# Kernel tuning notes

Hardware: AMD Instinct MI355X
Metric: run time of the kernel (lower is better)

Reference implementation:

```python
"""Hybrid bidirectional encoder trunk of DEPTH adaLN-conditioned, pre-RMSNorm residual layers.
Even layers: HGRN2 bidirectional gated linear recurrence (mixer A) in parallel with 2-D
neighbourhood attention over the token grid (mixer B), as head groups of one combined projection.
Odd layers: dilated sliding-window attention with ALiBi (mixer C, three dilation groups combined by
softmax denominators) in parallel with a multi-scale centred pooling mixer (mixer D).
Every layer is followed by a gated ConvFFN channel mixer; one final RMSNorm.
Inputs: x (BATCH, SEQ, D_MODEL) float32, c (BATCH, D_MODEL) float32, plus parameters.
Output: (BATCH, SEQ, D_MODEL).
"""
import jax, jax.numpy as jnp
from jax import lax

D_MODEL = 1024
BATCH = 8
SEQ = 4096
DEPTH = 4

GRID_W = 64
RMS_EPS = 1e-6
LB_FLOOR = 1e-12
MASK_VALUE = -1e30
A_DK = 128
A_DV = A_DK
A_WIDTH = D_MODEL // 2
A_HEADS = A_WIDTH // A_DK
HGRN_CHUNK = 32
B_DH = 64
B_WIDTH = D_MODEL - A_WIDTH
B_HEADS = B_WIDTH // B_DH
NA_KR = 8
NA_KC = 16
C_CONFIGS = ((128, 1), (512, 4), (2048, 16))
C_GROUPS = len(C_CONFIGS)
C_DH = 64
C_WIDTH = D_MODEL // 2
C_HPG = C_WIDTH // C_DH
ATTN_BLOCK = 128
POOL_WINDOWS = (2, 4, 8, 16)
POOL_CH = D_MODEL - C_WIDTH
POOL_GC = POOL_CH // len(POOL_WINDOWS)
D_FF = ((8 * D_MODEL // 3 + 255) // 256) * 256
FFN_CONV = 3
EVEN_IN = 5 * A_WIDTH + 3 * B_WIDTH
ODD_IN = 3 * C_GROUPS * C_WIDTH + POOL_CH
MIX_W = D_MODEL
N_EVEN = (DEPTH + 1) // 2
N_ODD = DEPTH // 2


F32 = jnp.float32


def _rmsnorm(x, g):
    xf = x.astype(F32)
    y = xf * lax.rsqrt(jnp.mean(xf * xf, axis=-1, keepdims=True) + RMS_EPS)
    return (y * g.astype(F32)).astype(x.dtype)


def _alibi_slopes(n):
    return jnp.exp2(-8.0 * jnp.arange(1, n + 1, dtype=F32) / n)


def _gla_scan(q, k, v, log_f):
    B, H, T, DK = q.shape
    DV = v.shape[-1]
    n = T // HGRN_CHUNK

    def chunks(a):
        return jnp.moveaxis(a.reshape(B, H, n, HGRN_CHUNK, a.shape[-1]), 2, 0)

    tril = jnp.tril(jnp.ones((HGRN_CHUNK, HGRN_CHUNK), dtype=bool))[:, :, None]

    def step(S, inp):
        qc, kc, vc, lfc = inp
        b = jnp.cumsum(lfc, axis=2)
        b_last = b[:, :, -1:, :]
        diff = b[:, :, :, None, :] - b[:, :, None, :, :]
        decay = jnp.where(tril, jnp.exp(jnp.where(tril, diff, 0.0)), 0.0)
        att = jnp.einsum('bhck,bhsk,bhcsk->bhcs', qc, kc, decay)
        o = jnp.einsum('bhcs,bhsv->bhcv', att, vc) + jnp.einsum('bhck,bhkv->bhcv', qc * jnp.exp(b), S)
        S = jnp.exp(b_last[:, :, 0, :, None]) * S + jnp.einsum('bhsk,bhsv->bhkv', kc * jnp.exp(b_last - b), vc)
        return S, o

    S0 = jnp.zeros((B, H, DK, DV), F32)
    _, o = lax.scan(step, S0, (chunks(q), chunks(k), chunks(v), chunks(log_f)))
    return jnp.moveaxis(o, 0, 2).reshape(B, H, T, DV)


def _hgrn2(z, lb, norm_g):
    B, T, _ = z.shape
    q, f_fwd, f_bwd, i, g = jnp.split(z.astype(F32), 5, axis=-1)

    def heads(a):
        return a.reshape(B, T, A_HEADS, -1).transpose(0, 2, 1, 3)

    q = heads(jax.nn.silu(q))
    v = heads(i)
    lb = lb.astype(F32).reshape(A_HEADS, 1, A_DK)
    log_lb = jnp.log(jnp.maximum(lb, LB_FLOOR))
    log_1m_lb = jnp.log1p(-lb)

    def gates(fz):
        fz = heads(fz)
        log_f = jnp.logaddexp(log_lb, log_1m_lb + jax.nn.log_sigmoid(fz))
        k = (1.0 - lb) * jax.nn.sigmoid(-fz)
        return k, log_f

    k_f, lf_f = gates(f_fwd)
    k_b, lf_b = gates(f_bwd)
    o_fwd = _gla_scan(q, k_f, v, lf_f)
    flip = lambda a: jnp.flip(a, axis=2)
    o_bwd = flip(_gla_scan(flip(q), flip(k_b), flip(v), flip(lf_b)))
    o = o_fwd + o_bwd
    o = o * lax.rsqrt(jnp.mean(o * o, axis=-1, keepdims=True) + RMS_EPS) * norm_g.astype(F32)
    return o.transpose(0, 2, 1, 3).reshape(B, T, A_WIDTH) * jax.nn.silu(g)


def _neighbourhood_attention(q, k, v, rpb):
    B, T, H, DH = q.shape
    rows = T // GRID_W
    kr = min(NA_KR, rows)
    grid = lambda a: a.astype(F32).reshape(B, rows, GRID_W, H, DH)
    qg, kg, vg = grid(q), grid(k), grid(v)
    col = jnp.arange(GRID_W)
    col_idx = jnp.clip(col - NA_KC // 2, 0, GRID_W - NA_KC)[:, None] + jnp.arange(NA_KC)[None, :]
    rpb_col = rpb.astype(F32)[:, :, col_idx - col[:, None] + NA_KC - 1]
    scale = DH ** -0.5

    def row_block(args):
        r, q_row = args
        rs = jnp.clip(r - kr // 2, 0, rows - kr)
        k_win = lax.dynamic_slice_in_dim(kg, rs, kr, axis=1)[:, :, col_idx]
        v_win = lax.dynamic_slice_in_dim(vg, rs, kr, axis=1)[:, :, col_idx]
        bias = rpb_col[:, rs + jnp.arange(kr) - r + NA_KR - 1]
        s = jnp.einsum('bchd,bicjhd->bhcij', q_row, k_win) * scale + jnp.transpose(bias, (0, 2, 1, 3))[None]
        p = jax.nn.softmax(s.reshape(B, H, GRID_W, kr * NA_KC), axis=-1).reshape(s.shape)
        return jnp.einsum('bhcij,bicjhd->bchd', p, v_win)

    o = lax.map(row_block, (jnp.arange(rows), jnp.moveaxis(qg, 1, 0)))
    return jnp.moveaxis(o, 0, 1).reshape(B, T, H * DH)


def _dilated_attention(q, k, v, slopes):
    B, T = q.shape[:2]
    scale = C_DH ** -0.5

    def block(t0):
        pos = t0 + jnp.arange(ATTN_BLOCK)
        q_blk = lax.dynamic_slice_in_dim(q, t0, ATTN_BLOCK, axis=1).astype(F32)
        outs, lses = [], []
        for g, (window, dil) in enumerate(C_CONFIGS):
            per_side = window // 2 // dil
            offs = dil * jnp.arange(-per_side, per_side + 1)
            idx = pos[:, None] + offs[None, :]
            valid = (idx >= 0) & (idx < T)
            idx = jnp.clip(idx, 0, T - 1)
            k_sel = k[:, idx, g].astype(F32)
            v_sel = v[:, idx, g].astype(F32)
            s = jnp.einsum('bqhd,bqjhd->bhqj', q_blk[:, :, g], k_sel) * scale
            s = s - slopes[g][:, None, None] * jnp.abs(offs).astype(F32)
            s = jnp.where(valid, s, MASK_VALUE)
            m = jnp.max(s, axis=-1, keepdims=True)
            p = jnp.exp(s - m)
            den = jnp.sum(p, axis=-1, keepdims=True)
            outs.append(jnp.einsum('bhqj,bqjhd->bhqd', p / den, v_sel))
            lses.append(m + jnp.log(den))
        w = jax.nn.softmax(jnp.stack(lses), axis=0)
        o = jnp.sum(w * jnp.stack(outs), axis=0)
        return jnp.transpose(o, (0, 2, 1, 3))

    o = lax.map(block, jnp.arange(T // ATTN_BLOCK) * ATTN_BLOCK)
    return jnp.moveaxis(o, 0, 1).reshape(B, T, C_HPG * C_DH)


def _multiscale_pool(u, w_groups, scale):
    B, T, _ = u.shape
    uf = u.astype(F32)
    cs = jnp.concatenate([jnp.zeros((B, 1, POOL_CH), F32), jnp.cumsum(uf, axis=1)], axis=1)
    t = jnp.arange(T)
    outs = []
    for g, w in enumerate(POOL_WINDOWS):
        lo = jnp.clip(t - w // 2, 0, T)
        hi = jnp.clip(t + w - w // 2, 0, T)
        sl = slice(g * POOL_GC, (g + 1) * POOL_GC)
        mean = (cs[:, hi, sl] - cs[:, lo, sl]) / (hi - lo).astype(F32)[None, :, None]
        outs.append(jnp.einsum('btc,cd->btd', mean - uf[:, :, sl], w_groups[g].astype(F32)))
    return (jnp.concatenate(outs, axis=-1) * scale.astype(F32)).astype(u.dtype)


def _conv_ffn(h, w_up, conv_w, conv_b, w_down):
    T = h.shape[1]
    gate, val = jnp.split(h @ w_up, 2, axis=-1)
    gp = jnp.pad(gate, ((0, 0), (FFN_CONV // 2, FFN_CONV // 2), (0, 0)))
    gate = conv_b + sum(gp[:, j:j + T] * conv_w[j] for j in range(FFN_CONV))
    return (jax.nn.silu(gate) * val) @ w_down


def setup_inputs(seed: int = 0) -> dict:
    key = jax.random.key(seed)
    ks = jax.random.split(key, 20)
    nrm = lambda k, shape, s=1.0: s * jax.random.normal(k, shape, F32)
    return {
        'x': nrm(ks[0], (BATCH, SEQ, D_MODEL)),
        'c': nrm(ks[1], (BATCH, D_MODEL)),
        'ada_w': nrm(ks[2], (DEPTH, D_MODEL, 6 * D_MODEL), 0.5 * D_MODEL ** -0.5),
        'ada_b': nrm(ks[3], (DEPTH, 6 * D_MODEL), 0.02),
        'norm_mix_g': 1.0 + nrm(ks[4], (DEPTH, D_MODEL), 0.1),
        'norm_ffn_g': 1.0 + nrm(ks[5], (DEPTH, D_MODEL), 0.1),
        'even_w_in': nrm(ks[6], (N_EVEN, D_MODEL, EVEN_IN), D_MODEL ** -0.5),
        'even_w_out': nrm(ks[7], (N_EVEN, MIX_W, D_MODEL), MIX_W ** -0.5),
        'hgrn_lb_logits': nrm(ks[8], (N_EVEN, A_WIDTH)),
        'hgrn_norm_g': 1.0 + nrm(ks[9], (N_EVEN, A_DV), 0.1),
        'na_rpb': nrm(ks[10], (N_EVEN, B_HEADS, 2 * NA_KR - 1, 2 * NA_KC - 1), 0.1),
        'odd_w_in': nrm(ks[11], (N_ODD, D_MODEL, ODD_IN), D_MODEL ** -0.5),
        'odd_w_out': nrm(ks[12], (N_ODD, MIX_W, D_MODEL), MIX_W ** -0.5),
        'pool_w': nrm(ks[13], (N_ODD, len(POOL_WINDOWS), POOL_GC, POOL_GC), POOL_GC ** -0.5),
        'pool_scale': 1.0 + nrm(ks[14], (N_ODD, POOL_CH), 0.1),
        'ffn_w_up': nrm(ks[15], (DEPTH, D_MODEL, 2 * D_FF), D_MODEL ** -0.5),
        'ffn_conv_w': nrm(ks[16], (DEPTH, FFN_CONV, D_FF), FFN_CONV ** -0.5),
        'ffn_conv_b': nrm(ks[17], (DEPTH, D_FF), 0.02),
        'ffn_w_down': nrm(ks[18], (DEPTH, D_FF, D_MODEL), D_FF ** -0.5),
        'final_norm_g': 1.0 + nrm(ks[19], (D_MODEL,), 0.1),
    }


def reference(x, c, ada_w, ada_b, norm_mix_g, norm_ffn_g, even_w_in, even_w_out, hgrn_lb_logits, hgrn_norm_g, na_rpb, odd_w_in, odd_w_out, pool_w, pool_scale, ffn_w_up, ffn_conv_w, ffn_conv_b, ffn_w_down, final_norm_g):
    B, T, _ = x.shape
    lb_soft = jax.nn.softmax(hgrn_lb_logits.astype(F32), axis=0)
    lower_bounds = jnp.cumsum(lb_soft, axis=0) - lb_soft[0]
    slopes = _alibi_slopes(C_GROUPS * C_HPG).reshape(C_GROUPS, C_HPG)
    c_act = jax.nn.silu(c)
    n_c = 3 * C_GROUPS * C_WIDTH
    for l in range(DEPTH):
        mod = c_act @ ada_w[l] + ada_b[l]
        sh1, sc1, g1, sh2, sc2, g2 = jnp.split(mod[:, None, :], 6, axis=-1)
        h = _rmsnorm(x, norm_mix_g[l]) * (1.0 + sc1) + sh1
        if l % 2 == 0:
            e = l // 2
            z = h @ even_w_in[e]
            o_a = _hgrn2(z[..., :5 * A_WIDTH], lower_bounds[e], hgrn_norm_g[e])
            q_b, k_b, v_b = jnp.split(z[..., 5 * A_WIDTH:], 3, axis=-1)
            shape_b = (B, T, B_HEADS, B_DH)
            o_b = _neighbourhood_attention(q_b.reshape(shape_b), k_b.reshape(shape_b), v_b.reshape(shape_b), na_rpb[e])
            mixed = jnp.concatenate([o_a.astype(h.dtype), o_b.astype(h.dtype)], axis=-1) @ even_w_out[e]
        else:
            o_i = l // 2
            z = h @ odd_w_in[o_i]
            q_c, k_c, v_c = jnp.split(z[..., :n_c], 3, axis=-1)
            shape_c = (B, T, C_GROUPS, C_HPG, C_DH)
            o_c = _dilated_attention(q_c.reshape(shape_c), k_c.reshape(shape_c), v_c.reshape(shape_c), slopes)
            o_d = _multiscale_pool(z[..., n_c:], pool_w[o_i], pool_scale[o_i])
            mixed = jnp.concatenate([o_c.astype(h.dtype), o_d], axis=-1) @ odd_w_out[o_i]
        x = x + g1 * mixed
        h = _rmsnorm(x, norm_ffn_g[l]) * (1.0 + sc2) + sh2
        x = x + g2 * _conv_ffn(h, ffn_w_up[l], ffn_conv_w[l], ffn_conv_b[l], ffn_w_down[l])
    return _rmsnorm(x, final_norm_g)
```

## Files before the change

kernel.hip:

```cpp
#include <hip/hip_runtime.h>
#include <hip/hip_cooperative_groups.h>
#include <cstdio>
#include <cstdint>
namespace cg = cooperative_groups;

#define LAS __attribute__((address_space(3)))
typedef unsigned short bf16_t;
typedef short bf16x8 __attribute__((ext_vector_type(8)));
typedef float f32x4 __attribute__((ext_vector_type(4)));
typedef float f32x2 __attribute__((ext_vector_type(2)));
typedef unsigned u32x4 __attribute__((ext_vector_type(4)));
typedef unsigned u32x2 __attribute__((ext_vector_type(2)));

constexpr int NB = 8, SEQ = 4096, DM = 1024, MTOK = NB * SEQ, DFF = 2816, DEPTH = 4;
constexpr int ZAW = 2560;
constexpr float RMS_EPS = 1e-6f;
constexpr float NEG_BIG = -1e30f;
constexpr float LOG2E = 1.4426950408889634f;

constexpr size_t SZ_MOD = (size_t)DEPTH * NB * 6 * DM * 4;
constexpr size_t OFF_MOD = 0;
constexpr size_t OFF_LB = OFF_MOD + SZ_MOD;
constexpr size_t OFF_PRM = OFF_LB + 4096;
constexpr size_t OFF_BAR = OFF_PRM + 4096;
constexpr size_t OFF_WIN = OFF_BAR + 16384;
constexpr size_t OFF_WOUT = OFF_WIN + (size_t)5120 * 1024 * 2;
constexpr size_t OFF_WUP = OFF_WOUT + (size_t)1024 * 1024 * 2;
constexpr size_t OFF_WDN = OFF_WUP + (size_t)5632 * 1024 * 2;
constexpr size_t SZ_WSET = OFF_WDN + (size_t)1024 * 2816 * 2 - OFF_WIN;
constexpr size_t OFF_HB = OFF_WIN + 3 * SZ_WSET;
constexpr size_t OFF_ZB = OFF_HB + (size_t)MTOK * DM * 2;
constexpr size_t SZ_ZB = (size_t)MTOK * 5632 * 2;
constexpr size_t WS_END = OFF_ZB + SZ_ZB;
constexpr size_t ZE_ZA = 0;
constexpr size_t ZE_QN = ZE_ZA + (size_t)MTOK * ZAW * 2;
constexpr size_t ZE_KN = ZE_QN + (size_t)MTOK * 512 * 2;
constexpr size_t ZE_VN = ZE_KN + (size_t)MTOK * 512 * 2;
constexpr size_t ZE_OF = ZE_VN + (size_t)MTOK * 512 * 2;
constexpr size_t ZE_OB = ZE_OF + (size_t)MTOK * 512 * 2;
static_assert(ZE_OB + (size_t)MTOK * 512 * 2 <= SZ_ZB, "even layout");
constexpr size_t ZO_QC = 0;
constexpr size_t ZO_KC = ZO_QC + (size_t)MTOK * 1536 * 2;
constexpr size_t ZO_VC = ZO_KC + (size_t)MTOK * 1536 * 2;
constexpr size_t ZO_PU = ZO_VC + (size_t)MTOK * 1536 * 2;
static_assert(ZO_PU + (size_t)MTOK * 512 * 2 <= SZ_ZB, "odd layout");

constexpr size_t ZF_U = 0;
constexpr size_t ZF_HG = ZF_U + (size_t)MTOK * DFF * 2;
constexpr size_t ZF_HV = ZF_HG + (size_t)512 * 4 * DFF * 4;
static_assert(ZF_HV + (size_t)512 * 2 * DFF * 4 <= SZ_ZB, "ffn layout");

struct Params {
    const float *x, *c, *ada_w, *ada_b, *nmg, *nfg, *ewin, *ewout, *lblog, *hng, *rpb, *owin, *owout, *poolw, *pools, *wup, *convw, *convb, *wdn, *fng;
    float* out; unsigned char* ws;
};

__device__ __forceinline__ int obid() { int t = blockIdx.x; asm volatile("" : "+s"(t)); return t; }
__device__ __forceinline__ int otid() { int t = threadIdx.x; asm volatile("" : "+v"(t)); return t; }
typedef __bf16 bf16x2_t __attribute__((ext_vector_type(2)));
#define GAS __attribute__((address_space(1)))
template <class T> __device__ __forceinline__ T gld(const void* p) { return *(const GAS T*)p; }
template <class T> __device__ __forceinline__ void gst(void* p, T v) { *(GAS T*)p = v; }
template <class T> __device__ __forceinline__ T gld_nt(const void* p) { return __builtin_nontemporal_load((const GAS T*)p); }
__device__ __forceinline__ float shx(float v, int m) { return __int_as_float(__builtin_amdgcn_ds_bpermute((otid() ^ m) << 2, __float_as_int(v))); }
__device__ __forceinline__ unsigned pk2(float lo, float hi) { f32x2 v = {lo, hi}; bf16x2_t b = __builtin_convertvector(v, bf16x2_t); return __builtin_bit_cast(unsigned, b); }
__device__ __forceinline__ float bf_lo(unsigned u) { return __uint_as_float(u << 16); }
__device__ __forceinline__ float bf_hi(unsigned u) { return __uint_as_float(u & 0xffff0000u); }
__device__ __forceinline__ float sigmoidf_(float v) { return __builtin_amdgcn_rcpf(1.0f + __expf(-v)); }
__device__ __forceinline__ float siluf_(float v) { return v * __builtin_amdgcn_rcpf(1.0f + __expf(-v)); }
__device__ __forceinline__ f32x4 mfma16(bf16x8 a, bf16x8 b, f32x4 c) { return __builtin_amdgcn_mfma_f32_16x16x32_bf16(a, b, c, 0, 0, 0); }
__device__ __forceinline__ bf16x8 mk8(u32x2 lo, u32x2 hi) { u32x4 t; t.x = lo.x; t.y = lo.y; t.z = hi.x; t.w = hi.y; return __builtin_bit_cast(bf16x8, t); }
__device__ __forceinline__ bf16x8 mk8u(unsigned a, unsigned b, unsigned c, unsigned d) { u32x4 t; t.x = a; t.y = b; t.z = c; t.w = d; return __builtin_bit_cast(bf16x8, t); }
__device__ __forceinline__ void unpack8(u32x4 r, float (&v)[8]) { v[0] = bf_lo(r.x); v[1] = bf_hi(r.x); v[2] = bf_lo(r.y); v[3] = bf_hi(r.y); v[4] = bf_lo(r.z); v[5] = bf_hi(r.z); v[6] = bf_lo(r.w); v[7] = bf_hi(r.w); }
__device__ __forceinline__ u32x4 pack8(const float (&v)[8]) { u32x4 o; o.x = pk2(v[0], v[1]); o.y = pk2(v[2], v[3]); o.z = pk2(v[4], v[5]); o.w = pk2(v[6], v[7]); return o; }

namespace pg8 {
constexpr int BM = 256, BK = 64, HALF = 128, HTB = HALF * BK * 2, STAGE_BYTES = 8 * HTB, NXCD = 8, WGM = 8;
__host__ __device__ __forceinline__ int lds_byte(int r, int c) { const int st = (r >> 4) * 2 + (c >> 5), rr = r & 15, cc = c & 31, ob = rr * 64 + cc * 2; return st * 1024 + (ob ^ (((ob >> 9) & 1) << 5)); }
__host__ __device__ __forceinline__ void stage_rc(int b, int& R, int& C) { const int st = b / 1024, sb = b % 1024, swz = sb ^ (((sb >> 9) & 1) << 5); R = (st >> 1) * 16 + swz / 64; C = (st & 1) * 32 + (swz % 64) / 2; }
__host__ __device__ __forceinline__ int perm32(int rho) { const int n = rho >> 4, i = rho & 15; return 8 * (i >> 2) + 4 * n + (i & 3); }

struct Unit { int pm, pn; };
struct Gemm { const bf16_t* A; const bf16_t* Bt; int M, N, K, lda, ldb; };

struct StaticOrder {
    int nM, nN, nwg, G, c;
    __device__ void init(int M, int N, int G_, int c_) { nM = M / BM; nN = N / BM; nwg = nM * nN; G = G_; c = c_; }
    __device__ bool next(int i, Unit& u) const {
        const int L = i * G + c; if (L >= nwg) return false;
        int wgid = L; { const int q = nwg / NXCD, r = nwg % NXCD, xcd = wgid % NXCD, off = wgid / NXCD; wgid = (xcd < r ? xcd * (q + 1) : r * (q + 1) + (xcd - r) * q) + off; }
        const int nig = WGM * nN, gid = wgid / nig, fm = gid * WGM, gsz = (nM - fm) < WGM ? (nM - fm) : WGM;
        u.pm = fm + ((wgid % nig) % gsz); u.pn = (wgid % nig) / gsz; return true;
    }
};

template <class Epi>
__device__ __forceinline__ void gemm_phase(LAS unsigned char* lds, const Gemm g, const StaticOrder& S, const Epi& E) {
    const int tid = otid(), wid = __builtin_amdgcn_readfirstlane(tid >> 6), lane = tid & 63, wr = wid >> 2, wc = wid & 3, fr = lane & 15, fq = lane >> 4;
    const int K = g.K, nt = K / BK;
    unsigned voffA[2], voffB[2];
#pragma unroll
    for (int i = 0; i < 2; ++i) { int R, C; stage_rc(tid * 16 + i * 8192, R, C); const int Rb = Epi::PERM ? ((R & ~31) + perm32(R & 31)) : R;
        voffA[i] = (unsigned)(R * g.lda + C) * 2u; voffB[i] = (unsigned)(Rb * g.ldb + C) * 2u; }
    const size_t kstep = (size_t)(BK * 2);
    const size_t hstepA = (size_t)HALF * g.lda * 2, hstepB = (size_t)HALF * g.ldb * 2;
    const size_t tstepA = 2 * hstepA, tstepB = 2 * hstepB;
    const unsigned ldsw = (unsigned)wid * 1024u;
    const int aoff = lds_byte(wr * 64 + fr, fq * 8), boff = lds_byte(wc * 32 + fr, fq * 8);
#define PG8_SA(b, h) (((b) * 2 + (h)) * HTB)
#define PG8_SB(b, h) ((4 + (b) * 2 + (h)) * HTB)
#define PG8_STAGE(bufoff, gbase, voff) do { _Pragma("unroll") for (int _i = 0; _i < 2; ++_i) \
        __builtin_amdgcn_global_load_lds((const unsigned*)((const char*)(gbase) + (voff)[_i]), (LAS unsigned*)(lds + (bufoff) + ldsw + _i * 8192), 16, 0, 0); } while (0)
#define PG8_LDA(dst, b, h) do { _Pragma("unroll") for (int m = 0; m < 4; ++m) _Pragma("unroll") for (int k = 0; k < 2; ++k) dst[m][k] = *(const LAS bf16x8*)(lds + PG8_SA(b, h) + aoff + m * 2048 + k * 1024); } while (0)
#define PG8_LDB(dst, b, h) do { _Pragma("unroll") for (int n = 0; n < 2; ++n) _Pragma("unroll") for (int k = 0; k < 2; ++k) dst[n][k] = *(const LAS bf16x8*)(lds + PG8_SB(b, h) + boff + n * 2048 + k * 1024); } while (0)
#define PG8_MMA(ai, bj, At, Bt) do { __builtin_amdgcn_s_setprio(1); _Pragma("unroll") for (int m = 0; m < 4; ++m) _Pragma("unroll") for (int n = 0; n < 2; ++n) _Pragma("unroll") for (int k = 0; k < 2; ++k) \
        acc[ai][bj][m][n] = __builtin_amdgcn_mfma_f32_16x16x32_bf16(Bt[n][k], At[m][k], acc[ai][bj][m][n], 0, 0, 0); __builtin_amdgcn_s_setprio(0); } while (0)
#define PG8_WAIT_V(n) asm volatile("s_waitcnt vmcnt(" #n ")" ::: "memory")
#define PG8_WAIT_L(n) asm volatile("s_waitcnt lgkmcnt(" #n ")" ::: "memory")
#define PG8_BAR __builtin_amdgcn_s_barrier()
#define PG8_SCHED __builtin_amdgcn_sched_barrier(0)
    Unit cur, nxt; int ui = 0;
    if (!S.next(0, cur)) return;
    f32x4 acc[2][2][4][2];
#pragma unroll
    for (int a = 0; a < 2; ++a)
#pragma unroll
        for (int b = 0; b < 2; ++b)
#pragma unroll
            for (int m = 0; m < 4; ++m)
#pragma unroll
                for (int n = 0; n < 2; ++n) acc[a][b][m][n] = (f32x4){0.f, 0.f, 0.f, 0.f};
    bf16x8 At[4][2], B0[2][2], B1[2][2];
    const char* cA = (const char*)g.A + (size_t)cur.pm * tstepA; const char* cB = (const char*)g.Bt + (size_t)cur.pn * tstepB;
    PG8_STAGE(PG8_SB(0, 0), cB, voffB); PG8_STAGE(PG8_SA(0, 0), cA, voffA); PG8_STAGE(PG8_SB(0, 1), cB + hstepB, voffB); PG8_STAGE(PG8_SA(0, 1), cA + hstepA, voffA);
    if (wr == 1) PG8_BAR;
    PG8_WAIT_V(4); PG8_BAR;
    PG8_STAGE(PG8_SB(1, 0), cB + kstep, voffB); PG8_STAGE(PG8_SA(1, 0), cA + kstep, voffA); PG8_STAGE(PG8_SB(1, 1), cB + hstepB + kstep, voffB);
    PG8_WAIT_V(6); PG8_BAR;
    for (;;) {
        const bool has_next = S.next(ui + 1, nxt);
        const char* nA = has_next ? (const char*)g.A + (size_t)nxt.pm * tstepA : cA; const char* nB = has_next ? (const char*)g.Bt + (size_t)nxt.pn * tstepB : cB;
        for (int t = 0; t < nt; t += 2) {
            const bool last = (t == nt - 2);
            const char* a1 = cA + (size_t)(t + 1) * kstep;
            const char* a2 = last ? nA : cA + (size_t)(t + 2) * kstep; const char* b2 = last ? nB : cB + (size_t)(t + 2) * kstep;
            const char* a3 = a2 + kstep; const char* b3 = b2 + kstep;
            PG8_LDB(B0, 0, 0); PG8_SCHED; PG8_LDA(At, 0, 0); PG8_STAGE(PG8_SA(1, 1), a1 + hstepA, voffA);
            PG8_WAIT_L(8); PG8_BAR; PG8_WAIT_L(0); PG8_MMA(0, 0, At, B0); PG8_BAR; PG8_SCHED;
            PG8_LDB(B1, 0, 1); PG8_STAGE(PG8_SB(0, 0), b2, voffB);
            PG8_BAR; PG8_WAIT_L(0); PG8_MMA(0, 1, At, B1); PG8_BAR;
            PG8_LDA(At, 0, 1); PG8_STAGE(PG8_SA(0, 0), a2, voffA);
            PG8_BAR; PG8_WAIT_L(0); PG8_MMA(1, 0, At, B0); PG8_BAR; PG8_SCHED;
            PG8_STAGE(PG8_SB(0, 1), b2 + hstepB, voffB);
            PG8_WAIT_V(6); PG8_BAR; PG8_MMA(1, 1, At, B1); PG8_BAR;
            PG8_LDB(B0, 1, 0); PG8_SCHED; PG8_LDA(At, 1, 0); PG8_STAGE(PG8_SA(0, 1), a2 + hstepA, voffA);
            PG8_WAIT_L(8); PG8_BAR; PG8_WAIT_L(0); PG8_MMA(0, 0, At, B0); PG8_BAR; PG8_SCHED;
            PG8_LDB(B1, 1, 1); PG8_STAGE(PG8_SB(1, 0), b3, voffB);
            PG8_BAR; PG8_WAIT_L(0); PG8_MMA(0, 1, At, B1); PG8_BAR;
            PG8_LDA(At, 1, 1); PG8_STAGE(PG8_SA(1, 0), a3, voffA);
            PG8_BAR; PG8_WAIT_L(0); PG8_MMA(1, 0, At, B0); PG8_BAR; PG8_SCHED;
            PG8_STAGE(PG8_SB(1, 1), b3 + hstepB, voffB);
            PG8_WAIT_V(6); PG8_BAR; PG8_MMA(1, 1, At, B1); PG8_BAR;
        }
        E(acc, cur, wr, wc, fr, fq);
        if (!has_next) break;
#pragma unroll
        for (int a = 0; a < 2; ++a)
#pragma unroll
            for (int b = 0; b < 2; ++b)
#pragma unroll
                for (int m = 0; m < 4; ++m)
#pragma unroll
                    for (int n = 0; n < 2; ++n) acc[a][b][m][n] = (f32x4){0.f, 0.f, 0.f, 0.f};
        cur = nxt; cA = nA; cB = nB; ++ui;
    }
    PG8_WAIT_V(0);
    if (wr == 0) PG8_BAR;
    PG8_BAR;
#undef PG8_SA
#undef PG8_SB
#undef PG8_STAGE
#undef PG8_LDA
#undef PG8_LDB
#undef PG8_MMA
#undef PG8_WAIT_V
#undef PG8_WAIT_L
#undef PG8_BAR
#undef PG8_SCHED
}
}
using pg8::Unit;

__device__ __forceinline__ void acc8(const f32x4 (&acc)[2][2][4][2], int ai, int bj, int m, float (&v)[8]) {
    const f32x4 a = acc[ai][bj][m][0], b = acc[ai][bj][m][1];
    v[0] = a[0]; v[1] = a[1]; v[2] = a[2]; v[3] = a[3]; v[4] = b[0]; v[5] = b[1]; v[6] = b[2]; v[7] = b[3];
}

struct EpiEvenIn {
    static constexpr bool PERM = true;
    bf16_t *za, *qn, *kn; const float* lb;
    __device__ __forceinline__ void operator()(const f32x4 (&acc)[2][2][4][2], const Unit& u, int wr, int wc, int fr, int fq) const {
        const int region = u.pn >> 1;
#pragma unroll
        for (int bj = 0; bj < 2; ++bj) {
            const int c8 = u.pn * 256 + bj * 128 + wc * 32 + 8 * fq;
            float lbv[8];
            if (region == 1 || region == 2) {
                const f32x4 l0 = gld<f32x4>(lb + (c8 & 511)), l1 = gld<f32x4>(lb + (c8 & 511) + 4);
                lbv[0] = l0[0]; lbv[1] = l0[1]; lbv[2] = l0[2]; lbv[3] = l0[3]; lbv[4] = l1[0]; lbv[5] = l1[1]; lbv[6] = l1[2]; lbv[7] = l1[3];
            } else {
#pragma unroll
                for (int i = 0; i < 8; ++i) lbv[i] = 0.f;
            }
#pragma unroll
            for (int ai = 0; ai < 2; ++ai)
#pragma unroll
                for (int m = 0; m < 4; ++m) {
                    const int r = u.pm * 256 + ai * 128 + wr * 64 + m * 16 + fr;
                    float v[8]; acc8(acc, ai, bj, m, v);
                    if (region == 0 || region == 4) {
#pragma unroll
                        for (int i = 0; i < 8; ++i) v[i] = siluf_(v[i]);
                    } else if (region == 1 || region == 2) {
#pragma unroll
                        for (int i = 0; i < 8; ++i) { const float f = fmaxf(lbv[i], 1e-12f) + (1.0f - lbv[i]) * sigmoidf_(v[i]); v[i] = __logf(f); }
                    } else if (region == 5) {
#pragma unroll
                        for (int i = 0; i < 8; ++i) v[i] *= 0.125f * LOG2E;
                    }
                    const u32x4 o = pack8(v);
// ... 144 lines not shown
                    const int j0 = 2 * jh, f = f8 + 4 * n + j0;
                    const f32x2 w0 = gld<f32x2>(cw + f), w1 = gld<f32x2>(cw + DFF + f), w2 = gld<f32x2>(cw + 2 * DFF + f), bb = gld<f32x2>(cb + f);
                    float o[2][4];
#pragma unroll
                    for (int h = 0; h < 2; ++h) {
                        float G[4], ru[4], rd[4];
#pragma unroll
                        for (int m = 0; m < 4; ++m) { G[m] = acc[ai][0][m][n][j0 + h]; ru[m] = rot_up(G[m]); rd[m] = rot_dn(G[m]); }
#pragma unroll
                        for (int m = 0; m < 4; ++m) {
                            const float up = fr > 0 ? ru[m] : (m > 0 ? ru[m > 0 ? m - 1 : 0] : 0.f);
                            const float dn = fr < 15 ? rd[m] : (m < 3 ? rd[m < 3 ? m + 1 : 3] : 0.f);
                            const float gt = bb[h] + up * w0[h] + G[m] * w1[h] + dn * w2[h];
                            o[h][m] = siluf_(gt) * acc[ai][1][m][n][j0 + h];
                        }
                    }
#pragma unroll
                    for (int m = 0; m < 4; ++m) pk[m][jh] = pk2(o[0][m], o[1][m]);
                    if (fr >= 14) {
                        gst<f32x2>(HG + ((size_t)span * 4 + (fr - 14)) * DFF + f, (f32x2){acc[ai][0][3][n][j0], acc[ai][0][3][n][j0 + 1]});
                        if (fr == 15) gst<f32x2>(HV + ((size_t)span * 2 + 0) * DFF + f, (f32x2){acc[ai][1][3][n][j0], acc[ai][1][3][n][j0 + 1]});
                    } else if (fr <= 1) {
                        gst<f32x2>(HG + ((size_t)span * 4 + 2 + fr) * DFF + f, (f32x2){acc[ai][0][0][n][j0], acc[ai][0][0][n][j0 + 1]});
                        if (fr == 0) gst<f32x2>(HV + ((size_t)span * 2 + 1) * DFF + f, (f32x2){acc[ai][1][0][n][j0], acc[ai][1][0][n][j0 + 1]});
                    }
                }
#pragma unroll
                for (int m = 0; m < 4; ++m) {
                    const bool edge = (m == 0 && fr == 0) || (m == 3 && fr == 15);
                    if (!edge) { u32x2 o2; o2.x = pk[m][0]; o2.y = pk[m][1]; gst<u32x2>(U + (size_t)(r0 + 16 * m + fr) * DFF + f8 + 4 * n, o2); }
                }
            }
        }
    }
};

__device__ __forceinline__ float wave_sum64(float v) {
#pragma unroll
    for (int o = 1; o < 64; o <<= 1) v += shx(v, o);
    return v;
}

__device__ __forceinline__ void tr_store(bf16_t* dst, int ldk, int k0, int dr0, const float* lds, int tid) {
    const int n = tid >> 3, kk = (tid & 7) * 8;
    float v[8];
#pragma unroll
    for (int j = 0; j < 8; ++j) v[j] = lds[(kk + j) * 65 + n];
    *(u32x4*)(dst + (size_t)(dr0 + n) * ldk + k0 + kk) = pack8(v);
}
__device__ __forceinline__ void tr_tile(const float* src, int ldn, int k0, int sc0, bf16_t* dst, int ldk, int dr0, float* lds, int tid) {
#pragma unroll
    for (int i = 0; i < 2; ++i) {
        const int r = (tid >> 4) + 32 * i, c4 = (tid & 15) * 4;
        const f32x4 v = gld_nt<f32x4>(src + (size_t)(k0 + r) * ldn + sc0 + c4);
        lds[r * 65 + c4 + 0] = v[0]; lds[r * 65 + c4 + 1] = v[1]; lds[r * 65 + c4 + 2] = v[2]; lds[r * 65 + c4 + 3] = v[3];
    }
    __syncthreads();
    tr_store(dst, ldk, k0, dr0, lds, tid);
    __syncthreads();
}
__device__ __forceinline__ void fold_tile(const float* pw, const float* ps, const float* wout, int k0, int n0, bf16_t* dst, float* lds, int tid) {
    const int c4 = (tid & 15) * 4;
#pragma unroll
    for (int i = 0; i < 2; ++i) {
        const int r = (tid >> 4) + 32 * i, kk = k0 + r - 512, g = kk >> 7, cc = kk & 127;
        const float* pwr = pw + ((size_t)(g * 128 + cc)) * 128;
        const float* psr = ps + g * 128;
        const float* wr_ = wout + (size_t)(512 + g * 128) * 1024 + n0 + c4;
        f32x4 a = {0.f, 0.f, 0.f, 0.f};
        for (int d = 0; d < 128; ++d) { const float s = pwr[d] * psr[d]; const f32x4 w4 = *(const f32x4*)(wr_ + (size_t)d * 1024); a += w4 * s; }
        lds[r * 65 + c4 + 0] = a[0]; lds[r * 65 + c4 + 1] = a[1]; lds[r * 65 + c4 + 2] = a[2]; lds[r * 65 + c4 + 3] = a[3];
    }
    __syncthreads();
    tr_store(dst, 1024, k0, n0, lds, tid);
    __syncthreads();
}
__device__ void convert_layer(const Params& p, int l, unsigned char* shm, int first_block, int nblocks) {
    float* lds = (float*)shm;
    const int tid = otid(), e = l >> 1, odd = l & 1;
    unsigned char* wb = p.ws + (size_t)(l % 3) * SZ_WSET;
    bf16_t* win = (bf16_t*)(wb + OFF_WIN); bf16_t* wout = (bf16_t*)(wb + OFF_WOUT); bf16_t* wup = (bf16_t*)(wb + OFF_WUP); bf16_t* wdn = (bf16_t*)(wb + OFF_WDN);
    const int nin = odd ? 5120 : 4096;
    const int T_IN = 16 * (nin / 64), T_OUT = 256, T_UP = 16 * 88, T_DN = 44 * 16;
    const int total = T_IN + T_OUT + T_UP + T_DN;
    for (int it = obid() - first_block; it < total; it += nblocks) {
        int r = it;
        if (r < T_IN) {
            const int nb = r >> 4, kb = r & 15, n0 = nb * 64;
            int sc0 = n0;
            if (odd) { if (n0 >= 3584) sc0 = n0 - 512; else if (n0 >= 3072) sc0 = n0 + 1536; }
            const float* src = odd ? p.owin + (size_t)e * 1024 * 5120 : p.ewin + (size_t)e * 1024 * 4096;
            tr_tile(src, nin, kb * 64, sc0, win, 1024, n0, lds, tid); continue;
        }
        r -= T_IN;
        if (r < T_OUT) {
            const int nb = r >> 4, kb = r & 15;
            const float* src = odd ? p.owout + (size_t)e * 1024 * 1024 : p.ewout + (size_t)e * 1024 * 1024;
            if (odd && kb >= 8) fold_tile(p.poolw + (size_t)e * 4 * 128 * 128, p.pools + (size_t)e * 512, src, kb * 64, nb * 64, wout, lds, tid);
            else tr_tile(src, 1024, kb * 64, nb * 64, wout, 1024, nb * 64, lds, tid);
            continue;
        }
        r -= T_OUT;
        if (r < T_UP) { const int nb = r >> 4, kb = r & 15, n0 = nb * 64, tile = n0 >> 8, within = n0 & 255;
            const int sc0 = within < 128 ? 128 * tile + within : DFF + 128 * tile + within - 128;
            tr_tile(p.wup + (size_t)l * 1024 * 5632, 5632, kb * 64, sc0, wup, 1024, n0, lds, tid); continue; }
        r -= T_UP;
        { const int nb = r / 44, kb = r % 44; tr_tile(p.wdn + (size_t)l * 2816 * 1024, 1024, kb * 64, nb * 64, wdn, 2816, nb * 64, lds, tid); }
    }
}

__device__ void prep_mod(const Params& p, unsigned char* shm) {
    float* cact = (float*)shm;
    float* red = (float*)(shm + 32768);
    float* mod = (float*)(p.ws + OFF_MOD);
    const int tid = otid(), w = tid >> 6, lane = tid & 63;
    if (obid() == gridDim.x - 1) {
        float* lbp = (float*)(p.ws + OFF_LB);
        const float a = p.lblog[tid], b = p.lblog[512 + tid], mx = fmaxf(a, b), ea = __expf(a - mx), eb = __expf(b - mx);
        lbp[tid] = 0.f; lbp[512 + tid] = eb / (ea + eb);
    }
    for (int i = tid; i < 8192; i += 512) cact[i] = siluf_(p.c[i]);
    __syncthreads();
    for (int item = obid(); item < 4 * 96; item += gridDim.x) {
        const int l = item / 96, n0 = (item % 96) * 64;
        float a[8];
#pragma unroll
        for (int b = 0; b < 8; ++b) a[b] = 0.f;
        const float* wp = p.ada_w + ((size_t)l * 1024 + w * 128) * 6144 + n0 + lane;
#pragma unroll 2
        for (int k = 0; k < 128; k += 4) {
            float wv[4];
#pragma unroll
            for (int j = 0; j < 4; ++j) wv[j] = gld_nt<float>(wp + (size_t)(k + j) * 6144);
#pragma unroll
            for (int b = 0; b < 8; ++b) {
                const f32x4 c4 = *(const f32x4*)(cact + b * 1024 + w * 128 + k);
                a[b] += c4[0] * wv[0] + c4[1] * wv[1] + c4[2] * wv[2] + c4[3] * wv[3];
            }
        }
#pragma unroll
        for (int b = 0; b < 8; ++b) red[(w * 8 + b) * 64 + lane] = a[b];
        __syncthreads();
        {
            const int b = tid >> 6;
            float s = p.ada_b[l * 6144 + n0 + lane];
#pragma unroll
            for (int ww = 0; ww < 8; ++ww) s += red[(ww * 8 + b) * 64 + lane];
            mod[((size_t)(l * 8 + b)) * 6144 + n0 + lane] = s;
        }
        __syncthreads();
    }
}

__device__ void norm_rows(const float* xin, const float* g, const float* modl, int sh_off, int sc_off, bf16_t* hb) {
    const int w = otid() >> 6, lane = otid() & 63;
    for (int row = obid() * 8 + w; row < MTOK; row += gridDim.x * 8) {
        const int b = row >> 12;
        const float* xr = xin + (size_t)row * DM;
        f32x4 v[4]; float ss = 0.f;
#pragma unroll
        for (int i = 0; i < 2; ++i) { v[2 * i] = gld_nt<f32x4>(xr + 512 * i + 8 * lane); v[2 * i + 1] = gld_nt<f32x4>(xr + 512 * i + 8 * lane + 4); }
#pragma unroll
        for (int i = 0; i < 4; ++i) ss += v[i][0] * v[i][0] + v[i][1] * v[i][1] + v[i][2] * v[i][2] + v[i][3] * v[i][3];
        const float rstd = rsqrtf(wave_sum64(ss) * (1.0f / DM) + RMS_EPS);
        const float* mb = modl + (size_t)b * 6144;
#pragma unroll
        for (int i = 0; i < 2; ++i) {
            const int c = 512 * i + 8 * lane;
            float o[8];
#pragma unroll
            for (int h2 = 0; h2 < 2; ++h2) {
                const f32x4 gv = *(const f32x4*)(g + c + 4 * h2), sc = *(const f32x4*)(mb + sc_off + c + 4 * h2), sh = *(const f32x4*)(mb + sh_off + c + 4 * h2);
#pragma unroll
                for (int j = 0; j < 4; ++j) o[4 * h2 + j] = v[2 * i + h2][j] * rstd * gv[j] * (1.0f + sc[j]) + sh[j];
            }
            *(u32x4*)(hb + (size_t)row * DM + c) = pack8(o);
        }
    }
}
__device__ void final_norm(float* x, const float* g) {
    const int w = otid() >> 6, lane = otid() & 63;
    for (int row = obid() * 8 + w; row < MTOK; row += gridDim.x * 8) {
        float* xr = x + (size_t)row * DM;
        f32x4 v[4]; float ss = 0.f;
#pragma unroll
        for (int i = 0; i < 4; ++i) { v[i] = gld_nt<f32x4>(xr + 256 * i + 4 * lane); ss += v[i][0] * v[i][0] + v[i][1] * v[i][1] + v[i][2] * v[i][2] + v[i][3] * v[i][3]; }
        const float rstd = rsqrtf(wave_sum64(ss) * (1.0f / DM) + RMS_EPS);
#pragma unroll
        for (int i = 0; i < 4; ++i) { const f32x4 gv = *(const f32x4*)(g + 256 * i + 4 * lane); *(f32x4*)(xr + 256 * i + 4 * lane) = v[i] * rstd * gv; }
    }
}

struct AttnState { f32x4 o[4]; float m, l; };
template <int NP>
__device__ __forceinline__ void attn_stepN(AttnState& st, const float (&s)[8 * NP], const bf16x8 (&vf)[NP][4]) {
    float mx = s[0];
#pragma unroll
    for (int i = 1; i < 8 * NP; ++i) mx = fmaxf(mx, s[i]);
    mx = fmaxf(mx, shx(mx, 16)); mx = fmaxf(mx, shx(mx, 32));
    const float mn = fmaxf(fmaxf(st.m, mx), -1e20f), alpha = __builtin_amdgcn_exp2f(st.m - mn);
    float ps = 0.f; bf16x8 pf[NP];
#pragma unroll
    for (int np = 0; np < NP; ++np) {
        float pv[8];
#pragma unroll
        for (int i = 0; i < 8; ++i) { pv[i] = __builtin_amdgcn_exp2f(s[8 * np + i] - mn); ps += pv[i]; }
        pf[np] = mk8u(pk2(pv[0], pv[1]), pk2(pv[2], pv[3]), pk2(pv[4], pv[5]), pk2(pv[6], pv[7]));
    }
    st.l = st.l * alpha + ps; st.m = mn;
#pragma unroll
    for (int dt = 0; dt < 4; ++dt) {
        st.o[dt] *= alpha;
#pragma unroll
        for (int np = 0; np < NP; ++np) st.o[dt] = mfma16(vf[np][dt], pf[np], st.o[dt]);
    }
}
__device__ __forceinline__ void attn_finish(AttnState& st, bf16_t* dst  ) {
    float l = st.l; l += shx(l, 16); l += shx(l, 32);
    const float inv = 1.0f / l;
#pragma unroll
    for (int dt = 0; dt < 4; ++dt) { u32x2 o; o.x = pk2(st.o[dt][0] * inv, st.o[dt][1] * inv); o.y = pk2(st.o[dt][2] * inv, st.o[dt][3] * inv); gst<u32x2>(dst + 16 * dt, o); }
}

__device__ void na_task(const Params& p, int e, int tk, int  ) {
    const int lane = otid() & 63, fr = lane & 15, fq = lane >> 4;
    const int seg = tk & 3, r = (tk >> 2) & 63, hh = (tk >> 8) & 7, b = tk >> 11, bh = b * 8 + hh;
    const bf16_t* qn = (const bf16_t*)(p.ws + OFF_ZB + ZE_QN) + (size_t)bh * 4096 * 64;
    const bf16_t* kn = (const bf16_t*)(p.ws + OFF_ZB + ZE_KN) + (size_t)bh * 4096 * 64;
    const bf16_t* vn = (const bf16_t*)(p.ws + OFF_ZB + ZE_VN) + (size_t)bh * 64 * 4096;
    const float* rpb = p.rpb + (size_t)(e * 8 + hh) * 15 * 31;
    const int c0 = 16 * seg, cw = seg == 0 ? 0 : (seg == 1 ? 8 : (seg == 2 ? 24 : 32));
    const int rs = min(max(r - 4, 0), 56);
    const int c = c0 + fr, cs = min(max(c - 8, 0), 48);
    const int dcol = cw + 4 * fq - c + 15, wlo = cs - c + 15;
    const bf16_t* qrow = qn + (size_t)(r * 64 + c) * 64 + 8 * fq;
    const bf16x8 q0 = gld<bf16x8>(qrow), q1 = gld<bf16x8>(qrow + 32);
    AttnState st;
#pragma unroll
    for (int dt = 0; dt < 4; ++dt) st.o[dt] = (f32x4){0.f, 0.f, 0.f, 0.f};
// ... 242 lines not shown
    }
}

__device__ void ffn_fix(const Params& p, int l) {
    bf16_t* U = (bf16_t*)(p.ws + OFF_ZB + ZF_U); const float* HG = (const float*)(p.ws + OFF_ZB + ZF_HG); const float* HV = (const float*)(p.ws + OFF_ZB + ZF_HV);
    const float* cw = p.convw + (size_t)l * 3 * DFF; const float* cb = p.convb + (size_t)l * DFF;
    for (int idx = obid() * 512 + otid(); idx < 352 * 1024; idx += gridDim.x * 512) {
        const int sb = idx / 352, f8 = (idx - sb * 352) * 8, s = sb >> 1, last = sb & 1;
        const int row = 64 * s + (last ? 63 : 0), t = row & 4095;
        const float* gc = HG + ((size_t)s * 4 + (last ? 1 : 2)) * DFF + f8;
        const float* gu = last ? HG + ((size_t)s * 4 + 0) * DFF + f8 : HG + ((size_t)(s - 1) * 4 + 1) * DFF + f8;
        const float* gd = last ? HG + ((size_t)(s + 1) * 4 + 2) * DFF + f8 : HG + ((size_t)s * 4 + 3) * DFF + f8;
        const float* vv = HV + ((size_t)s * 2 + (last ? 0 : 1)) * DFF + f8;
        const bool has_up = last || t > 0, has_dn = !last || t < 4095;
        float o[8];
#pragma unroll
        for (int h = 0; h < 2; ++h) {
            const f32x4 z4 = {0.f, 0.f, 0.f, 0.f};
            const f32x4 c4 = *(const f32x4*)(gc + 4 * h), u4 = has_up ? *(const f32x4*)(gu + 4 * h) : z4, d4 = has_dn ? *(const f32x4*)(gd + 4 * h) : z4, v4 = *(const f32x4*)(vv + 4 * h);
            const f32x4 w0 = *(const f32x4*)(cw + f8 + 4 * h), w1 = *(const f32x4*)(cw + DFF + f8 + 4 * h), w2 = *(const f32x4*)(cw + 2 * DFF + f8 + 4 * h), bb = *(const f32x4*)(cb + f8 + 4 * h);
#pragma unroll
            for (int j = 0; j < 4; ++j) o[4 * h + j] = siluf_(bb[j] + u4[j] * w0[j] + c4[j] * w1[j] + d4[j] * w2[j]) * v4[j];
        }
        *(u32x4*)(U + (size_t)row * DFF + f8) = pack8(o);
    }
}

__device__ void hgrn_combine(const Params& p, int e) {
    const bf16_t* of = (const bf16_t*)(p.ws + OFF_ZB + ZE_OF); const bf16_t* ob = (const bf16_t*)(p.ws + OFF_ZB + ZE_OB);
    const bf16_t* za = (const bf16_t*)(p.ws + OFF_ZB + ZE_ZA);
    bf16_t* hb = (bf16_t*)(p.ws + OFF_HB);
    const int w = otid() >> 6, lane = otid() & 63;
    const float* hg = p.hng + e * 128 + ((8 * lane) & 127);
    for (int tok = obid() * 8 + w; tok < MTOK; tok += gridDim.x * 8) {
        float a[8], bb[8], gs[8];
        unpack8(*(const u32x4*)(of + (size_t)tok * 512 + 8 * lane), a); unpack8(*(const u32x4*)(ob + (size_t)tok * 512 + 8 * lane), bb);
        unpack8(*(const u32x4*)(za + (size_t)tok * ZAW + 2048 + 8 * lane), gs);
        float ss = 0.f;
#pragma unroll
        for (int i = 0; i < 8; ++i) { a[i] += bb[i]; ss += a[i] * a[i]; }
        ss += shx(ss, 1); ss += shx(ss, 2); ss += shx(ss, 4); ss += shx(ss, 8);
        const float rstd = rsqrtf(ss * (1.0f / 128.0f) + RMS_EPS);
#pragma unroll
        for (int i = 0; i < 8; ++i) a[i] = a[i] * rstd * hg[i] * gs[i];
        *(u32x4*)(hb + (size_t)tok * DM + 8 * lane) = pack8(a);
    }
}

__device__ void hgrn_chain(const Params& p, int chain, unsigned char* shm) {
    const int tid = otid(), w = __builtin_amdgcn_readfirstlane(tid >> 6), lane = tid & 63, fr = lane & 15, fq = lane >> 4;
    const int b = chain >> 3, hh = (chain >> 1) & 3, dir = chain & 1;
    bf16_t* QP = (bf16_t*)(shm); bf16_t* QT = (bf16_t*)(shm + 8704); bf16_t* KT = (bf16_t*)(shm + 17408);
    bf16_t* KC = (bf16_t*)(shm + 26112); bf16_t* VC = (bf16_t*)(shm + 36352); bf16_t* ATT = (bf16_t*)(shm + 46592);
    float* DD = (float*)(shm + 49152); float* GT = (float*)(shm + 49664);
    const bf16_t* za = (const bf16_t*)(p.ws + OFF_ZB + ZE_ZA) + (size_t)b * 4096 * ZAW;
    bf16_t* od = (bf16_t*)(p.ws + OFF_ZB + (dir ? ZE_OB : ZE_OF)) + (size_t)b * 4096 * 512 + hh * 128;
    const int qcol = hh * 128 + 2 * lane, lcol = 512 * (1 + dir) + hh * 128 + 2 * lane, vcol = 1536 + hh * 128 + 2 * lane;
    const int Vs = 16 * w;
    for (int i = tid; i < 32 * 40 / 2; i += 512) ((unsigned*)ATT)[i] = 0u;
    f32x4 S[8];
#pragma unroll
    for (int kt = 0; kt < 8; ++kt) S[kt] = (f32x4){0.f, 0.f, 0.f, 0.f};
    unsigned rq[4], rl[4], rv[4];
#pragma unroll
    for (int j = 0; j < 4; ++j) {
        const int s = 4 * w + j, t = dir ? 4095 - s : s;
        const bf16_t* row = za + (size_t)t * ZAW;
        rq[j] = gld<unsigned>(row + qcol); rl[j] = gld<unsigned>(row + lcol); rv[j] = gld<unsigned>(row + vcol);
    }
    {
        float a0 = 0.f, a1 = 0.f;
#pragma unroll
        for (int j = 0; j < 4; ++j) { a0 += bf_lo(rl[j]); a1 += bf_hi(rl[j]); }
        *(f32x2*)(GT + w * 128 + 2 * lane) = (f32x2){a0, a1};
    }
    __syncthreads();
    u32x2 po[2] = {(u32x2){0u, 0u}, (u32x2){0u, 0u}};
    for (int ci = 0; ci < 128; ++ci) {
        unsigned cq[4], cl[4], cv[4];
#pragma unroll
        for (int j = 0; j < 4; ++j) { cq[j] = rq[j]; cl[j] = rl[j]; cv[j] = rv[j]; }
        if (ci + 1 < 128) {
#pragma unroll
            for (int j = 0; j < 4; ++j) {
                const int s = 32 * (ci + 1) + 4 * w + j, t = dir ? 4095 - s : s;
                const bf16_t* row = za + (size_t)t * ZAW;
                rq[j] = gld<unsigned>(row + qcol); rl[j] = gld<unsigned>(row + lcol); rv[j] = gld<unsigned>(row + vcol);
            }
        }
        if (ci > 0) {
#pragma unroll
            for (int nt = 0; nt < 2; ++nt) { const int sp = 32 * (ci - 1) + 16 * nt + fr, tp = dir ? 4095 - sp : sp; gst<u32x2>(od + (size_t)tp * 512 + Vs + 4 * fq, po[nt]); }
        }
        float lf0[4], lf1[4], p0[4], p1[4];
        float a0 = 0.f, a1 = 0.f;
#pragma unroll
        for (int j = 0; j < 4; ++j) { lf0[j] = bf_lo(cl[j]); lf1[j] = bf_hi(cl[j]); a0 += lf0[j]; a1 += lf1[j]; p0[j] = a0; p1[j] = a1; }
        float off0 = 0.f, off1 = 0.f, tot0 = 0.f, tot1 = 0.f;
#pragma unroll
        for (int ww = 0; ww < 8; ++ww) { const f32x2 g = *(const f32x2*)(GT + ww * 128 + 2 * lane); if (ww < w) { off0 += g[0]; off1 += g[1]; } tot0 += g[0]; tot1 += g[1]; }
        float kk0[4], kk1[4];
        {
            float f0[4], f1[4];
#pragma unroll
            for (int j = 0; j < 4; ++j) { f0[j] = __expf(lf0[j]); f1[j] = __expf(lf1[j]); }
            float eb0 = __expf(off0), eb1 = __expf(off1);
            const float ci0 = __expf(fminf(-tot0, 80.f)), ci1 = __expf(fminf(-tot1, 80.f));
            float ek0[4], ek1[4];
            ek0[3] = __expf(tot0 - (off0 + p0[3])); ek1[3] = __expf(tot1 - (off1 + p1[3]));
#pragma unroll
            for (int j = 2; j >= 0; --j) { ek0[j] = ek0[j + 1] * f0[j + 1]; ek1[j] = ek1[j + 1] * f1[j + 1]; }
#pragma unroll
            for (int j = 0; j < 4; ++j) {
                const int tau = 4 * w + j;
                eb0 *= f0[j]; eb1 *= f1[j];
                const float q0 = bf_lo(cq[j]), q1 = bf_hi(cq[j]);
                kk0[j] = (1.0f - f0[j]) * ek0[j]; kk1[j] = (1.0f - f1[j]) * ek1[j];
                *(unsigned*)(QP + tau * 136 + 2 * lane) = pk2(q0 * eb0, q1 * eb1);
                *(unsigned*)(KT + tau * 136 + 2 * lane) = pk2(kk0[j] * ci0, kk1[j] * ci1);
            }
        }
        { u32x2 o;
          o.x = pk2(kk0[0], kk0[1]); o.y = pk2(kk0[2], kk0[3]); *(u32x2*)(KC + (2 * lane) * 40 + 4 * w) = o;
          o.x = pk2(kk1[0], kk1[1]); o.y = pk2(kk1[2], kk1[3]); *(u32x2*)(KC + (2 * lane + 1) * 40 + 4 * w) = o;
          o.x = (cv[0] & 0xffffu) | (cv[1] << 16); o.y = (cv[2] & 0xffffu) | (cv[3] << 16); *(u32x2*)(VC + (2 * lane) * 40 + 4 * w) = o;
          o.x = (cv[0] >> 16) | (cv[1] & 0xffff0000u); o.y = (cv[2] >> 16) | (cv[3] & 0xffff0000u); *(u32x2*)(VC + (2 * lane + 1) * 40 + 4 * w) = o; }
        if (w == 0) *(f32x2*)(DD + 2 * lane) = (f32x2){__expf(tot0), __expf(tot1)};
        __syncthreads();
        if (w < 3) {
            const int st_ = (w == 2) ? 1 : 0, ct_ = (w == 0) ? 0 : 1;
            f32x4 at = {0.f, 0.f, 0.f, 0.f};
// ... 274 lines not shown
```

Measured before the change: 5.963 ms.

## Restructure GEMM pipeline stages, align epilogue barriers, double-buffer HGRN chunk LDS

Adds an SP2 schedule to the persistent GEMM main loop that loads both B halves up front and issues two MMAs per barrier phase. It also reorders the prologue staging and moves the wave-group barrier alignment around the epilogue. The HGRN chain now ping-pongs its K/V/decay LDS buffers across chunks, which may allow a barrier between chunks to be dropped, though that part of the change is not visible. Nontemporal loads are swapped for ordinary loads in several memory-bound kernels. The HGRN change needs more LDS, which could reduce occupancy, and the new GEMM schedule changes how waits overlap with loads.

Result: faster. 5.600 ms, median of 3 (-6.1%).

```diff
diff --git a/kernel.hip b/kernel.hip
--- a/kernel.hip
+++ b/kernel.hip
@@ -61,7 +61,6 @@
 #define GAS __attribute__((address_space(1)))
 template <class T> __device__ __forceinline__ T gld(const void* p) { return *(const GAS T*)p; }
 template <class T> __device__ __forceinline__ void gst(void* p, T v) { *(GAS T*)p = v; }
-template <class T> __device__ __forceinline__ T gld_nt(const void* p) { return __builtin_nontemporal_load((const GAS T*)p); }
 __device__ __forceinline__ float shx(float v, int m) { return __int_as_float(__builtin_amdgcn_ds_bpermute((otid() ^ m) << 2, __float_as_int(v))); }
 __device__ __forceinline__ unsigned pk2(float lo, float hi) { f32x2 v = {lo, hi}; bf16x2_t b = __builtin_convertvector(v, bf16x2_t); return __builtin_bit_cast(unsigned, b); }
 __device__ __forceinline__ float bf_lo(unsigned u) { return __uint_as_float(u << 16); }
@@ -94,7 +93,7 @@
     }
 };
 
-template <class Epi>
+template <class Epi, bool ALIGN_EPI = true, bool SP2 = true>
 __device__ __forceinline__ void gemm_phase(LAS unsigned char* lds, const Gemm g, const StaticOrder& S, const Epi& E) {
     const int tid = otid(), wid = __builtin_amdgcn_readfirstlane(tid >> 6), lane = tid & 63, wr = wid >> 2, wc = wid & 3, fr = lane & 15, fq = lane >> 4;
     const int K = g.K, nt = K / BK;
@@ -132,11 +131,19 @@
                 for (int n = 0; n < 2; ++n) acc[a][b][m][n] = (f32x4){0.f, 0.f, 0.f, 0.f};
     bf16x8 At[4][2], B0[2][2], B1[2][2];
     const char* cA = (const char*)g.A + (size_t)cur.pm * tstepA; const char* cB = (const char*)g.Bt + (size_t)cur.pn * tstepB;
+    if constexpr (SP2) {
+        PG8_STAGE(PG8_SB(0, 0), cB, voffB); PG8_STAGE(PG8_SB(0, 1), cB + hstepB, voffB); PG8_STAGE(PG8_SA(0, 0), cA, voffA); PG8_STAGE(PG8_SA(0, 1), cA + hstepA, voffA);
+        if (wr == 1) PG8_BAR;
+        PG8_WAIT_V(2); PG8_BAR;
+        PG8_STAGE(PG8_SB(1, 0), cB + kstep, voffB); PG8_STAGE(PG8_SA(1, 0), cA + kstep, voffA); PG8_STAGE(PG8_SB(1, 1), cB + hstepB + kstep, voffB);
+        PG8_WAIT_V(6); PG8_BAR;
+    } else {
     PG8_STAGE(PG8_SB(0, 0), cB, voffB); PG8_STAGE(PG8_SA(0, 0), cA, voffA); PG8_STAGE(PG8_SB(0, 1), cB + hstepB, voffB); PG8_STAGE(PG8_SA(0, 1), cA + hstepA, voffA);
     if (wr == 1) PG8_BAR;
     PG8_WAIT_V(4); PG8_BAR;
     PG8_STAGE(PG8_SB(1, 0), cB + kstep, voffB); PG8_STAGE(PG8_SA(1, 0), cA + kstep, voffA); PG8_STAGE(PG8_SB(1, 1), cB + hstepB + kstep, voffB);
     PG8_WAIT_V(6); PG8_BAR;
+    }
     for (;;) {
         const bool has_next = S.next(ui + 1, nxt);
         const char* nA = has_next ? (const char*)g.A + (size_t)nxt.pm * tstepA : cA; const char* nB = has_next ? (const char*)g.Bt + (size_t)nxt.pn * tstepB : cB;
@@ -145,6 +152,16 @@
             const char* a1 = cA + (size_t)(t + 1) * kstep;
             const char* a2 = last ? nA : cA + (size_t)(t + 2) * kstep; const char* b2 = last ? nB : cB + (size_t)(t + 2) * kstep;
             const char* a3 = a2 + kstep; const char* b3 = b2 + kstep;
+            if constexpr (SP2) {
+            PG8_LDB(B0, 0, 0); PG8_LDB(B1, 0, 1); PG8_SCHED; PG8_LDA(At, 0, 0); PG8_STAGE(PG8_SA(1, 1), a1 + hstepA, voffA);
+            PG8_WAIT_V(8); PG8_WAIT_L(0); PG8_BAR; PG8_MMA(0, 0, At, B0); PG8_MMA(0, 1, At, B1); PG8_BAR; PG8_SCHED;
+            PG8_LDA(At, 0, 1); PG8_STAGE(PG8_SB(0, 0), b2, voffB); PG8_STAGE(PG8_SB(0, 1), b2 + hstepB, voffB); PG8_STAGE(PG8_SA(0, 0), a2, voffA);
+            PG8_WAIT_V(8); PG8_WAIT_L(0); PG8_BAR; PG8_MMA(1, 0, At, B0); PG8_MMA(1, 1, At, B1); PG8_BAR; PG8_SCHED;
+            PG8_LDB(B0, 1, 0); PG8_LDB(B1, 1, 1); PG8_SCHED; PG8_LDA(At, 1, 0); PG8_STAGE(PG8_SA(0, 1), a2 + hstepA, voffA);
+            PG8_WAIT_V(8); PG8_WAIT_L(0); PG8_BAR; PG8_MMA(0, 0, At, B0); PG8_MMA(0, 1, At, B1); PG8_BAR; PG8_SCHED;
+            PG8_LDA(At, 1, 1); PG8_STAGE(PG8_SB(1, 0), b3, voffB); PG8_STAGE(PG8_SB(1, 1), b3 + hstepB, voffB); PG8_STAGE(PG8_SA(1, 0), a3, voffA);
+            PG8_WAIT_V(8); PG8_WAIT_L(0); PG8_BAR; PG8_MMA(1, 0, At, B0); PG8_MMA(1, 1, At, B1); PG8_BAR; PG8_SCHED;
+            } else {
             PG8_LDB(B0, 0, 0); PG8_SCHED; PG8_LDA(At, 0, 0); PG8_STAGE(PG8_SA(1, 1), a1 + hstepA, voffA);
             PG8_WAIT_L(8); PG8_BAR; PG8_WAIT_L(0); PG8_MMA(0, 0, At, B0); PG8_BAR; PG8_SCHED;
             PG8_LDB(B1, 0, 1); PG8_STAGE(PG8_SB(0, 0), b2, voffB);
@@ -161,7 +178,9 @@
             PG8_BAR; PG8_WAIT_L(0); PG8_MMA(1, 0, At, B0); PG8_BAR; PG8_SCHED;
             PG8_STAGE(PG8_SB(1, 1), b3 + hstepB, voffB);
             PG8_WAIT_V(6); PG8_BAR; PG8_MMA(1, 1, At, B1); PG8_BAR;
-        }
+            }
+        }
+        if constexpr (ALIGN_EPI) { if (wr == 0) PG8_BAR; }
         E(acc, cur, wr, wc, fr, fq);
         if (!has_next) break;
 #pragma unroll
@@ -173,9 +192,10 @@
 #pragma unroll
                     for (int n = 0; n < 2; ++n) acc[a][b][m][n] = (f32x4){0.f, 0.f, 0.f, 0.f};
         cur = nxt; cA = nA; cB = nB; ++ui;
+        if constexpr (ALIGN_EPI) { if (wr == 1) PG8_BAR; }
     }
     PG8_WAIT_V(0);
-    if (wr == 0) PG8_BAR;
+    if constexpr (!ALIGN_EPI) { if (wr == 0) PG8_BAR; }
     PG8_BAR;
 #undef PG8_SA
 #undef PG8_SB
@@ -426,7 +446,7 @@
 #pragma unroll
     for (int i = 0; i < 2; ++i) {
         const int r = (tid >> 4) + 32 * i, c4 = (tid & 15) * 4;
-        const f32x4 v = gld_nt<f32x4>(src + (size_t)(k0 + r) * ldn + sc0 + c4);
+        const f32x4 v = *(const f32x4*)(src + (size_t)(k0 + r) * ldn + sc0 + c4);
         lds[r * 65 + c4 + 0] = v[0]; lds[r * 65 + c4 + 1] = v[1]; lds[r * 65 + c4 + 2] = v[2]; lds[r * 65 + c4 + 3] = v[3];
     }
     __syncthreads();
@@ -505,7 +525,7 @@
         for (int k = 0; k < 128; k += 4) {
             float wv[4];
 #pragma unroll
-            for (int j = 0; j < 4; ++j) wv[j] = gld_nt<float>(wp + (size_t)(k + j) * 6144);
+            for (int j = 0; j < 4; ++j) wv[j] = wp[(size_t)(k + j) * 6144];
 #pragma unroll
             for (int b = 0; b < 8; ++b) {
                 const f32x4 c4 = *(const f32x4*)(cact + b * 1024 + w * 128 + k);
@@ -533,7 +553,7 @@
         const float* xr = xin + (size_t)row * DM;
         f32x4 v[4]; float ss = 0.f;
 #pragma unroll
-        for (int i = 0; i < 2; ++i) { v[2 * i] = gld_nt<f32x4>(xr + 512 * i + 8 * lane); v[2 * i + 1] = gld_nt<f32x4>(xr + 512 * i + 8 * lane + 4); }
+        for (int i = 0; i < 2; ++i) { v[2 * i] = *(const f32x4*)(xr + 512 * i + 8 * lane); v[2 * i + 1] = *(const f32x4*)(xr + 512 * i + 8 * lane + 4); }
 #pragma unroll
         for (int i = 0; i < 4; ++i) ss += v[i][0] * v[i][0] + v[i][1] * v[i][1] + v[i][2] * v[i][2] + v[i][3] * v[i][3];
         const float rstd = rsqrtf(wave_sum64(ss) * (1.0f / DM) + RMS_EPS);
@@ -558,7 +578,7 @@
         float* xr = x + (size_t)row * DM;
         f32x4 v[4]; float ss = 0.f;
 #pragma unroll
-        for (int i = 0; i < 4; ++i) { v[i] = gld_nt<f32x4>(xr + 256 * i + 4 * lane); ss += v[i][0] * v[i][0] + v[i][1] * v[i][1] + v[i][2] * v[i][2] + v[i][3] * v[i][3]; }
+        for (int i = 0; i < 4; ++i) { v[i] = *(const f32x4*)(xr + 256 * i + 4 * lane); ss += v[i][0] * v[i][0] + v[i][1] * v[i][1] + v[i][2] * v[i][2] + v[i][3] * v[i][3]; }
         const float rstd = rsqrtf(wave_sum64(ss) * (1.0f / DM) + RMS_EPS);
 #pragma unroll
         for (int i = 0; i < 4; ++i) { const f32x4 gv = *(const f32x4*)(g + 256 * i + 4 * lane); *(f32x4*)(xr + 256 * i + 4 * lane) = v[i] * rstd * gv; }
@@ -907,7 +927,9 @@
     const int b = chain >> 3, hh = (chain >> 1) & 3, dir = chain & 1;
     bf16_t* QP = (bf16_t*)(shm); bf16_t* QT = (bf16_t*)(shm + 8704); bf16_t* KT = (bf16_t*)(shm + 17408);
     bf16_t* KC = (bf16_t*)(shm + 26112); bf16_t* VC = (bf16_t*)(shm + 36352); bf16_t* ATT = (bf16_t*)(shm + 46592);
-    float* DD = (float*)(shm + 49152); float* GT = (float*)(shm + 49664);
+    float* GT = (float*)(shm + 49664);
+    bf16_t* const KC1 = (bf16_t*)(shm + 53760); bf16_t* const VC1 = (bf16_t*)(shm + 64000); float* const DD0 = (float*)(shm + 49152); float* const DD1 = (float*)(shm + 74240);
+    bf16_t* const KC0 = KC; bf16_t* const VC0 = VC;
     const bf16_t* za = (const bf16_t*)(p.ws + OFF_ZB + ZE_ZA) + (size_t)b * 4096 * ZAW;
     bf16_t* od = (bf16_t*)(p.ws + OFF_ZB + (dir ? ZE_OB : ZE_OF)) + (size_t)b * 4096 * 512 + hh * 128;
     const int qcol = hh * 128 + 2 * lane, lcol = 512 * (1 + dir) + hh * 128 + 2 * lane, vcol = 1536 + hh * 128 + 2 * lane;
@@ -932,6 +954,7 @@
     __syncthreads();
     u32x2 po[2] = {(u32x2){0u, 0u}, (u32x2){0u, 0u}};
     for (int ci = 0; ci < 128; ++ci) {
+        KC = (ci & 1) ? KC1 : KC0; VC = (ci & 1) ? VC1 : VC0; float* DD = (ci & 1) ? DD1 : DD0;
         unsigned cq[4], cl[4], cv[4];
 #pragma unroll
         for (int j = 0; j < 4; ++j) { cq[j] = rq[j]; cl[j] = rl[j]; cv[j] = rv[j]; }
```
